# Performance work log

Measured on AMD Instinct MI355X. Metric: run time of the kernel, lower is better.

Reference implementation:

```python
"""Hybrid bidirectional encoder trunk, two layers, applied with shared weights to two request batches.

Inputs: x_prompt (BATCH, SEQ, D_MODEL), x_sample (DEC_BATCH, DEC_SEQ, D_MODEL), plus per-layer weights.
Outputs: (y_prompt (BATCH, SEQ, D_MODEL), y_sample (DEC_BATCH, DEC_SEQ, D_MODEL)).
Even layers: one combined input projection split into bidirectional gated linear attention (GLA, chunked,
low-rank decay gates, 4 heads) and FNet Fourier mixing (4 channel groups), concatenated into one output projection.
Odd layers: grouped-query softmax attention with QK RMS-norm and 2-D axial rotary positions, 128-query blocks.
Every layer is followed by a SwiGLU FFN; all sub-layers are pre-RMSNorm residual.
"""
import jax, jax.numpy as jnp
from jax import lax
import numpy as np

D_MODEL = 1024
BATCH = 8
SEQ = 4096
DEPTH = 2
DEC_BATCH = 8
DEC_SEQ = 2048

GRID_W = 64
NORM_EPS = 1e-6
GLA_HEADS = 4
GLA_DK = 64
GLA_DV = 128
GLA_RANK = 16
GLA_GATE_NORM = 16.0
GLA_CHUNK = 64
FNET_GROUPS = 4
FNET_GW = 128
ATTN_HEADS = 8
KV_HEADS = 2
HEAD_DIM = 128
ROPE_THETA = 10000.0
Q_BLOCK = 128
FFN_HIDDEN = -(-8 * D_MODEL // (3 * 256)) * 256
AB_IN = 2 * GLA_HEADS * GLA_DK + 2 * GLA_HEADS * GLA_DV + 2 * GLA_RANK + FNET_GROUPS * FNET_GW
AB_OUT = GLA_HEADS * GLA_DV + FNET_GROUPS * FNET_GW
C_IN = (ATTN_HEADS + 2 * KV_HEADS) * HEAD_DIM


def rms_norm(x, gain):
    xf = x.astype(jnp.float32)
    y = xf * lax.rsqrt(jnp.mean(xf * xf, axis=-1, keepdims=True) + NORM_EPS)
    return (y * gain.astype(jnp.float32)).astype(x.dtype)


def gla_direction(q, k, v, g):
    b_, s_, h_, dk = q.shape
    dv = v.shape[-1]
    n = s_ // GLA_CHUNK
    qc = q.reshape(b_, n, GLA_CHUNK, h_, dk)
    kc = k.reshape(b_, n, GLA_CHUNK, h_, dk)
    vc = v.reshape(b_, n, GLA_CHUNK, h_, dv)
    gc = g.reshape(b_, n, GLA_CHUNK, h_, dk)
    bcum = jnp.cumsum(gc, axis=2)
    q_in = qc * jnp.exp(bcum)
    k_in = kc * jnp.exp(-bcum)
    lower = jnp.tril(jnp.ones((GLA_CHUNK, GLA_CHUNK), dtype=bool))
    att = jnp.where(lower, jnp.einsum('bnihd,bnjhd->bnhij', q_in, k_in), 0.0)
    o_intra = jnp.einsum('bnhij,bnjhe->bnihe', att, vc)
    b_last = bcum[:, :, -1]
    d_state = jnp.einsum('bnjhd,bnjhe->bnhde', kc * jnp.exp(b_last[:, :, None] - bcum), vc)

    def step(state, inp):
        ds, dec = inp
        return dec[..., None] * state + ds, state

    init = jnp.zeros((b_, h_, dk, dv), jnp.float32)
    _, s_prev = lax.scan(step, init, (jnp.moveaxis(d_state, 1, 0), jnp.moveaxis(jnp.exp(b_last), 1, 0)))
    s_prev = jnp.moveaxis(s_prev, 0, 1)
    o_inter = jnp.einsum('bnihd,bnhde->bnihe', q_in, s_prev)
    return (o_intra + o_inter).reshape(b_, s_, h_, dv)


def ab_mixer(x, norm_g, w_in, up_f, bias_f, up_b, bias_b, out_g, w_out):
    b_, s_, _ = x.shape
    f32 = jnp.float32
    h = rms_norm(x, norm_g)
    sizes = [GLA_HEADS * GLA_DK, GLA_HEADS * GLA_DK, GLA_HEADS * GLA_DV, GLA_HEADS * GLA_DV, GLA_RANK, GLA_RANK]
    cuts = [int(c) for c in np.cumsum(sizes)]
    q, k, v, r, lf, lb, f = jnp.split(h @ w_in, cuts, axis=-1)
    q = q.astype(f32).reshape(b_, s_, GLA_HEADS, GLA_DK) * (GLA_DK ** -0.5)
    k = k.astype(f32).reshape(b_, s_, GLA_HEADS, GLA_DK)
    v = v.astype(f32).reshape(b_, s_, GLA_HEADS, GLA_DV)
    g_f = (jax.nn.log_sigmoid(lf.astype(f32) @ up_f.astype(f32) + bias_f.astype(f32)) / GLA_GATE_NORM).reshape(b_, s_, GLA_HEADS, GLA_DK)
    g_b = (jax.nn.log_sigmoid(lb.astype(f32) @ up_b.astype(f32) + bias_b.astype(f32)) / GLA_GATE_NORM).reshape(b_, s_, GLA_HEADS, GLA_DK)
    o_f = gla_direction(q, k, v, g_f)
    o_b = jnp.flip(gla_direction(jnp.flip(q, 1), jnp.flip(k, 1), jnp.flip(v, 1), jnp.flip(g_b, 1)), 1)
    o = rms_norm(o_f + o_b, out_g).reshape(b_, s_, GLA_HEADS * GLA_DV) * jax.nn.silu(r.astype(f32))
    fg = f.astype(f32).reshape(b_, s_, FNET_GROUPS, FNET_GW)
    fo = jnp.real(jnp.fft.fft2(fg, axes=(1, 3), norm='ortho')).reshape(b_, s_, FNET_GROUPS * FNET_GW)
    mixed = jnp.concatenate([o, fo], axis=-1).astype(x.dtype) @ w_out
    return x + mixed


def axial_angles(s_):
    rows = s_ // GRID_W
    row_idx = jnp.repeat(jnp.arange(rows), GRID_W).astype(jnp.float32)
    col_idx = jnp.tile(jnp.arange(GRID_W), rows).astype(jnp.float32)
    half = HEAD_DIM // 2
    inv = ROPE_THETA ** (-jnp.arange(0, half, 2, dtype=jnp.float32) / half)
    return row_idx[:, None] * inv[None, :], col_idx[:, None] * inv[None, :]


def rope_rotate(x, ang):
    m = ang.shape[-1]
    x1, x2 = x[..., :m], x[..., m:]
    c = jnp.cos(ang)[:, None, :]
    s = jnp.sin(ang)[:, None, :]
    return jnp.concatenate([x1 * c - x2 * s, x2 * c + x1 * s], axis=-1)


def apply_axial_rope(x, ang_row, ang_col):
    half = HEAD_DIM // 2
    xf = x.astype(jnp.float32)
    out = jnp.concatenate([rope_rotate(xf[..., :half], ang_row), rope_rotate(xf[..., half:], ang_col)], axis=-1)
    return out.astype(x.dtype)


def c_mixer(x, norm_g, w_in, qn_g, kn_g, w_out):
    b_, s_, _ = x.shape
    h = rms_norm(x, norm_g)
    q, k, v = jnp.split(h @ w_in, [ATTN_HEADS * HEAD_DIM, (ATTN_HEADS + KV_HEADS) * HEAD_DIM], axis=-1)
    q = rms_norm(q.reshape(b_, s_, ATTN_HEADS, HEAD_DIM), qn_g)
    k = rms_norm(k.reshape(b_, s_, KV_HEADS, HEAD_DIM), kn_g)
    v = v.reshape(b_, s_, KV_HEADS, HEAD_DIM)
    ang_row, ang_col = axial_angles(s_)
    q = apply_axial_rope(q, ang_row, ang_col)
    k = apply_axial_rope(k, ang_row, ang_col)
    group = ATTN_HEADS // KV_HEADS
    nblk = s_ // Q_BLOCK
    qb = jnp.moveaxis(q.reshape(b_, nblk, Q_BLOCK, KV_HEADS, group, HEAD_DIM), 1, 0)
    scale = HEAD_DIM ** -0.5

    def block(qblk):
        sc = jnp.einsum('bqkgd,bskd->bkgqs', qblk, k).astype(jnp.float32) * scale
        pr = jax.nn.softmax(sc, axis=-1).astype(v.dtype)
        return jnp.einsum('bkgqs,bskd->bqkgd', pr, v)

    o = lax.map(block, qb)
    o = jnp.moveaxis(o, 0, 1).reshape(b_, s_, ATTN_HEADS * HEAD_DIM)
    return x + o @ w_out


def swiglu_ffn(x, norm_g, w_gate, w_up, w_down):
    h = rms_norm(x, norm_g)
    return x + (jax.nn.silu(h @ w_gate) * (h @ w_up)) @ w_down


def trunk(x, ab_norm, ab_w_in, gla_up_f, gla_bias_f, gla_up_b, gla_bias_b, gla_out_norm, ab_w_out,
          c_norm, c_w_in, c_q_norm, c_k_norm, c_w_out, ffn_norm, ffn_w_gate, ffn_w_up, ffn_w_down):
    for i in range(DEPTH):
        j = i // 2
        if i % 2 == 0:
            x = ab_mixer(x, ab_norm[j], ab_w_in[j], gla_up_f[j], gla_bias_f[j], gla_up_b[j], gla_bias_b[j],
                         gla_out_norm[j], ab_w_out[j])
        else:
            x = c_mixer(x, c_norm[j], c_w_in[j], c_q_norm[j], c_k_norm[j], c_w_out[j])
        x = swiglu_ffn(x, ffn_norm[i], ffn_w_gate[i], ffn_w_up[i], ffn_w_down[i])
    return x


def setup_inputs(seed: int = 0) -> dict:
    key = jax.random.key(seed)
    ks = jax.random.split(key, 24)
    ne = (DEPTH + 1) // 2
    no = DEPTH // 2
    f32 = jnp.float32

    def nrm(k, shape, scale):
        return jax.random.normal(k, shape, f32) * scale

    def gain(k, shape):
        return 1.0 + 0.01 * jax.random.normal(k, shape, f32)

    return {
        'x_prompt': nrm(ks[0], (BATCH, SEQ, D_MODEL), 1.0),
        'x_sample': nrm(ks[1], (DEC_BATCH, DEC_SEQ, D_MODEL), 1.0),
        'ab_norm': gain(ks[2], (ne, D_MODEL)),
        'ab_w_in': nrm(ks[3], (ne, D_MODEL, AB_IN), D_MODEL ** -0.5),
        'gla_up_f': nrm(ks[4], (ne, GLA_RANK, GLA_HEADS * GLA_DK), GLA_RANK ** -0.5),
        'gla_bias_f': nrm(ks[5], (ne, GLA_HEADS * GLA_DK), 0.1),
        'gla_up_b': nrm(ks[6], (ne, GLA_RANK, GLA_HEADS * GLA_DK), GLA_RANK ** -0.5),
        'gla_bias_b': nrm(ks[7], (ne, GLA_HEADS * GLA_DK), 0.1),
        'gla_out_norm': gain(ks[8], (ne, GLA_DV)),
        'ab_w_out': nrm(ks[9], (ne, AB_OUT, D_MODEL), AB_OUT ** -0.5),
        'c_norm': gain(ks[10], (no, D_MODEL)),
        'c_w_in': nrm(ks[11], (no, D_MODEL, C_IN), D_MODEL ** -0.5),
        'c_q_norm': gain(ks[12], (no, HEAD_DIM)),
        'c_k_norm': gain(ks[13], (no, HEAD_DIM)),
        'c_w_out': nrm(ks[14], (no, ATTN_HEADS * HEAD_DIM, D_MODEL), (ATTN_HEADS * HEAD_DIM) ** -0.5),
        'ffn_norm': gain(ks[15], (DEPTH, D_MODEL)),
        'ffn_w_gate': nrm(ks[16], (DEPTH, D_MODEL, FFN_HIDDEN), D_MODEL ** -0.5),
        'ffn_w_up': nrm(ks[17], (DEPTH, D_MODEL, FFN_HIDDEN), D_MODEL ** -0.5),
        'ffn_w_down': nrm(ks[18], (DEPTH, FFN_HIDDEN, D_MODEL), FFN_HIDDEN ** -0.5),
    }


def reference(x_prompt, x_sample, ab_norm, ab_w_in, gla_up_f, gla_bias_f, gla_up_b, gla_bias_b, gla_out_norm,
              ab_w_out, c_norm, c_w_in, c_q_norm, c_k_norm, c_w_out, ffn_norm, ffn_w_gate, ffn_w_up, ffn_w_down):
    y_prompt = trunk(x_prompt, ab_norm, ab_w_in, gla_up_f, gla_bias_f, gla_up_b, gla_bias_b, gla_out_norm, ab_w_out,
                     c_norm, c_w_in, c_q_norm, c_k_norm, c_w_out, ffn_norm, ffn_w_gate, ffn_w_up, ffn_w_down)
    y_sample = trunk(x_sample, ab_norm, ab_w_in, gla_up_f, gla_bias_f, gla_up_b, gla_bias_b, gla_out_norm, ab_w_out,
                     c_norm, c_w_in, c_q_norm, c_k_norm, c_w_out, ffn_norm, ffn_w_gate, ffn_w_up, ffn_w_down)
    return (y_prompt, y_sample)
```

## Files before the change

### kernel.hip

```cpp
#include <hip/hip_runtime.h>
#include <hip/hip_cooperative_groups.h>
#include <cstdio>
#include <cstdint>
namespace cg = cooperative_groups;
#define DEVI __device__ __forceinline__
namespace pg8 {
#define PG8_LAS __attribute__((address_space(3)))
typedef unsigned short bf16_t;
typedef short bf16x8 __attribute__((ext_vector_type(8)));
typedef float f32x4 __attribute__((ext_vector_type(4)));
typedef unsigned u32x4 __attribute__((ext_vector_type(4)));
constexpr int BM = 256, BK = 64, HALF = 128, HTB = HALF * BK * 2  , STAGE_BYTES = 8 * HTB, NXCD = 8, WGM = 8;

__host__ __device__ __forceinline__ int lds_byte(int r, int c) { const int st = (r >> 4) * 2 + (c >> 5), rr = r & 15, cc = c & 31, ob = rr * 64 + cc * 2; return st * 1024 + (ob ^ (((ob >> 9) & 1) << 5)); }
__host__ __device__ __forceinline__ void stage_rc(int b, int& R, int& C) { const int st = b / 1024, sb = b % 1024, swz = sb ^ (((sb >> 9) & 1) << 5); R = (st >> 1) * 16 + swz / 64; C = (st & 1) * 32 + (swz % 64) / 2; }
__host__ __device__ __forceinline__ int perm32(int rho) { const int n = rho >> 4, i = rho & 15; return 8 * (i >> 2) + 4 * n + (i & 3); }

struct Unit { int pm, pn; };
struct Gemm { const bf16_t* A; const bf16_t* Bt; int M, N, K; };

struct StaticOrder {
    int nM, nN, nwg, G, c;
    __host__ __device__ void init(int M, int N, int G_, int c_) { nM = M / BM; nN = N / BM; nwg = nM * nN; G = G_; c = c_; }
    __host__ __device__ bool next(int i, Unit& u) const {
// ... 140 lines not shown
constexpr int TP = 32768, TS = 16384, TT = TP + TS, DM = 1024, FFH = 2816, SP = 4096, SS = 2048;
constexpr float EPS = 1e-6f;
constexpr size_t MiB = 1u << 20;
constexpr size_t WS_CTL = 0, CTL_BYTES = 64 * 1024;
constexpr size_t WS_ROPE = 1 * MiB;
constexpr size_t WS_W_AB1 = 2 * MiB;
constexpr size_t WS_W_FT = 6 * MiB;
constexpr size_t WS_W_ABO = 8 * MiB;
constexpr size_t WS_W_GU0 = 10 * MiB;
constexpr size_t WS_W_D0 = 21 * MiB;
constexpr size_t WS_W_QKV = 27 * MiB;
constexpr size_t WS_W_CO = 30 * MiB;
constexpr size_t WS_W_GU1 = 32 * MiB;
constexpr size_t WS_W_D1 = 43 * MiB;
constexpr size_t WS_DEC = 49 * MiB;
constexpr size_t WS_C4 = 51 * MiB, WS_S4 = 59 * MiB;
constexpr size_t WS_C2 = 67 * MiB, WS_S2 = 69 * MiB;
constexpr size_t WS_HM = 1 * MiB + 64 * 1024;
constexpr size_t WS_YMID = 1 * MiB + 128 * 1024;
constexpr size_t WS_PCP = 91 * MiB, WS_PSP = 107 * MiB;
constexpr size_t WS_PCS = 123 * MiB, WS_PSS = 131 * MiB;
constexpr size_t WS_SSQ = 1 * MiB + 256 * 1024;
constexpr size_t WS_XBA = 51 * MiB;
constexpr size_t WS_XBB = 147 * MiB;
constexpr size_t WS_H = WS_XBB;
constexpr size_t WS_BIG = 243 * MiB;
constexpr size_t WS_QKVR = WS_BIG;
constexpr size_t WS_G = WS_BIG + 144 * MiB;
constexpr size_t WS_FOLDF = WS_BIG;
constexpr size_t WS_FOLDG = WS_BIG + 4 * MiB;
constexpr size_t WS_ACT = WS_BIG;
constexpr size_t WS_Q = WS_BIG, WS_K = WS_BIG + 96 * MiB, WS_V = WS_BIG + 120 * MiB, WS_AO = WS_BIG + 144 * MiB;
constexpr size_t WS_END = WS_BIG + 264 * MiB;
constexpr size_t OUT_YTPC = 0, OUT_YTPS = 16 * MiB, OUT_YTSC = 32 * MiB, OUT_YTSS = 40 * MiB, OUT_HS = 96 * MiB, OUT_HD = 144 * MiB, OUT_DST = 96 * MiB;
constexpr int TF = 24576, TFP = 16384;

// ... 54 lines not shown
                    for (int j = 0; j < 4; ++j) { a[j] = silu(g0[j]) * u0[j]; b[j] = silu(g1[j]) * u1[j]; }
                    __builtin_nontemporal_store(pk8(a, b), (u32x4*)(O0 + (size_t)row * FFH + u.pn * 128 + cb));
                } else {
#pragma unroll
                    for (int bj = 0; bj < 2; ++bj) {
                        f32x4 v0 = acc[ai][bj][m][0] * rs, v1 = acc[ai][bj][m][1] * rs;
                        const int c = bj * 128 + cb;
                        if constexpr (MODE == EM_AB1) {
                            if (u.pn < 2) { __builtin_nontemporal_store(pk8(v0, v1), (u32x4*)(O0 + (size_t)u.pn * ((size_t)TT * 256) + (size_t)row * 256 + c)); }
                            else if (u.pn < 6) { __builtin_nontemporal_store(pk8(v0, v1), (u32x4*)(O0 + (size_t)(u.pn >> 1) * ((size_t)TT * 512) + (size_t)row * 512 + (u.pn & 1) * 256 + c)); }
                            else { const int dir = u.pn - 6;
                                const f32x4 b0 = ga[bj][0], b1 = ga[bj][1];
                                f32x4 a, b;
#pragma unroll
                                for (int j = 0; j < 4; ++j) { a[j] = logsig(v0[j] + b0[j]) * 0.0625f; b[j] = logsig(v1[j] + b1[j]) * 0.0625f; }
                                float* gp = F0 + (size_t)row * 512 + dir * 256 + c; __builtin_nontemporal_store(a, (f32x4*)gp); __builtin_nontemporal_store(b, (f32x4*)(gp + 4)); }
                        } else if constexpr (MODE == EM_AB1T) {
                            const int cc = row, part = cc >> 9, t0 = (u.pn - 96 * part) * 256;
                            bf16_t* dst;
                            if (t0 < TFP) { const int b = t0 >> 11, s = (t0 & 2047) + c; dst = O0 + (size_t)part * (4096 * 2048) + (size_t)(b * 512 + (cc & 511)) * 2048 + s; }
                            else { const int tt = t0 - TFP, b = tt >> 10, s = (tt & 1023) + c; dst = O1 + (size_t)part * (4096 * 1024) + (size_t)(b * 512 + (cc & 511)) * 1024 + s; }
                            __builtin_nontemporal_store(pk8(v0, v1), (u32x4*)dst);
                        } else if constexpr (MODE == EM_FNETP) {
                            __builtin_nontemporal_store(pk8(v0, v1), (u32x4*)(O0 + ((size_t)(u.pn >> 1) * 2048 + row) * 512 + (u.pn & 1) * 256 + c));
                        } else if constexpr (MODE == EM_FNETS) {
                            __builtin_nontemporal_store(pk8(v0, v1), (u32x4*)(O0 + ((size_t)(u.pn >> 1) * 1024 + row) * 512 + (u.pn & 1) * 256 + c));
                        } else if constexpr (MODE == EM_RESIN) {
                            const float* xp = (row < TP ? X0 + (size_t)row * 1024 : X1 + (size_t)(row - TP) * 1024) + u.pn * 256 + c;
                            const f32x4 x0 = *(const f32x4*)xp + v0, x1 = *(const f32x4*)(xp + 4) + v1;
                            ssq += (x0[0] * x0[0] + x0[1] * x0[1]) + (x0[2] * x0[2] + x0[3] * x0[3]) + (x1[0] * x1[0] + x1[1] * x1[1]) + (x1[2] * x1[2] + x1[3] * x1[3]);
                            __builtin_nontemporal_store(pk8(x0, x1), (u32x4*)(XBN + (size_t)row * 1024 + u.pn * 256 + c));
// ... 8 lines not shown
                            else { float* op = F0 + (size_t)row * 1024 + u.pn * 256 + c; __builtin_nontemporal_store(x0, (f32x4*)op); __builtin_nontemporal_store(x1, (f32x4*)(op + 4)); }
                        } else if constexpr (MODE == EM_QKV) {
                            bf16_t* dst;
                            if (u.pn < 4) dst = O0 + (size_t)row * 1024 + u.pn * 256 + c;
                            else if (u.pn == 4) dst = O1 + (size_t)row * 256 + c;
                            else dst = O2 + (size_t)row * 256 + c;
                            *(u32x4*)dst = pk8(v0, v1);
                        }
                    }
                    if constexpr (MODE == EM_RESIN || (MODE == EM_RES && NEXT)) { ssq += __shfl_xor(ssq, 16); ssq += __shfl_xor(ssq, 32); if (fq == 0) atomicAdd(SQO + row, ssq); }
                }
            }
    }
};

DEVI void p_fold(const float* win, const float* upf, const float* upb, bf16_t* WFT, bf16_t* WG, float* tab, int gw, int NGW, int lane) {
    if (threadIdx.x < 128) tab[threadIdx.x] = cospif((float)threadIdx.x * (1.f / 64.f));
    __syncthreads();
    for (int it = gw; it < 1024 * 16; it += NGW) {
        const int k = it >> 4, cb = it & 15, cc = cb * 64 + lane, part = cc >> 9, g = (cc >> 7) & 3, l = cc & 127;
        const float* wr = win + (size_t)k * 2080 + 1568 + g * 128;
        const int sh = part ? 96 : 0;
        float acc = 0.f;
#pragma unroll 8
        for (int w = 0; w < 128; ++w) acc += wr[w] * tab[(w * l + sh) & 127];
        WFT[(size_t)cc * 1024 + k] = f2bf(acc);
    }
    for (int it = gw; it < 1024 * 8; it += NGW) {
        const int k = it >> 3, nb = it & 7, n = nb * 64 + lane, dir = n >> 8, nn = n & 255;
        const float* wr = win + (size_t)k * 2080 + 1536 + dir * 16;
        const float* up = dir ? upb : upf;
        float acc = 0.f;
#pragma unroll
        for (int r = 0; r < 16; ++r) acc += wr[r] * up[r * 256 + nn];
        WG[(size_t)n * 1024 + k] = f2bf(acc);
    }
    __syncthreads();
}
DEVI void p_dft(bf16_t* C, bf16_t* Sn, int S, int logS, int gt, int NGT) {
    const int lri = logS - 4;
    const long total = (long)(S / 2) << lri;
    const float nrm = rsqrtf((float)S * 128.f), xs = 2.f / (float)S;
    for (long it = gt; it < 2 * total; it += NGT) {
        const int part = it >= total; const long i2 = part ? it - total : it;
        const int k = (int)(i2 >> lri), s0 = (int)(i2 & ((1 << lri) - 1)) * 8;
        float v[8];
#pragma unroll
        for (int j = 0; j < 8; ++j) { const int idx = (k * (s0 + j)) & (S - 1); const float x = (float)idx * xs; v[j] = (part ? sinpif(x) : cospif(x)) * nrm; }
        u32x4 w; w.x = pk2(v[0], v[1]); w.y = pk2(v[2], v[3]); w.z = pk2(v[4], v[5]); w.w = pk2(v[6], v[7]);
        *(u32x4*)((part ? Sn : C) + (size_t)k * (S / 2) + s0) = w;
// ... 54 lines not shown
        const int ra = tb + j, rb = pair ? tb + S - j : ra;
        const f32x4* xa = (const f32x4*)(ra < TP ? x_p + (size_t)ra * DM : x_s + (size_t)(ra - TP) * DM) + lane;
        const f32x4* xb = (const f32x4*)(rb < TP ? x_p + (size_t)rb * DM : x_s + (size_t)(rb - TP) * DM) + lane;
        f32x4 va[4], vb[4]; float sa = 0.f, sb = 0.f;
#pragma unroll
        for (int t = 0; t < 4; ++t) { va[t] = xa[64 * t]; vb[t] = xb[64 * t]; }
#pragma unroll
        for (int t = 0; t < 4; ++t) { sa += (va[t].x * va[t].x + va[t].y * va[t].y) + (va[t].z * va[t].z + va[t].w * va[t].w); sb += (vb[t].x * vb[t].x + vb[t].y * vb[t].y) + (vb[t].z * vb[t].z + vb[t].w * vb[t].w); }
        sa = wave_sum(sa); sb = wave_sum(sb);
        const float rsa = rsqrtf(sa * (1.f / DM) + EPS), rsb = pair ? rsqrtf(sb * (1.f / DM) + EPS) : 0.f;
        if (lane == 0) { SQ[ra] = sa; if (pair) SQ[rb] = sb; }
        u32x2* oa = (u32x2*)(XB + (size_t)ra * DM) + lane; u32x2* ob = (u32x2*)(XB + (size_t)rb * DM) + lane;
        u32x2* os = (u32x2*)((j == S / 2 ? HM + (size_t)q * DM : HS + (size_t)(tfb + j) * DM)) + lane; u32x2* od = (u32x2*)(HD + (size_t)(tfb + (j == S / 2 ? 0 : j)) * DM) + lane;
#pragma unroll
        for (int t = 0; t < 4; ++t) { const f32x4 ga = va[t] * gv[t], gb = vb[t] * gv[t];
            u32x2 w; w.x = pk2(ga.x, ga.y); w.y = pk2(ga.z, ga.w); oa[64 * t] = w;
            if (pair) { w.x = pk2(gb.x, gb.y); w.y = pk2(gb.z, gb.w); ob[64 * t] = w; }
            const f32x4 ha = ga * rsa, hb = gb * rsb;
            w.x = pk2(ha.x + hb.x, ha.y + hb.y); w.y = pk2(ha.z + hb.z, ha.w + hb.w); os[64 * t] = w;
            if (j != S / 2) { w.x = pk2(ha.x - hb.x, ha.y - hb.y); w.y = pk2(ha.z - hb.z, ha.w - hb.w); od[64 * t] = w; } }
    }
}
DEVI void p_norm(const float* src0, const float* src1, const float* gain, bf16_t* H, float* SQ, int gw, int NGW, int lane) {
    f32x4 gv[4];
#pragma unroll
    for (int j = 0; j < 4; ++j) gv[j] = *((const f32x4*)gain + lane + 64 * j);
    for (int m = gw; m < TT; m += NGW) {
        const f32x4* xr = (const f32x4*)(m < TP ? src0 + (size_t)m * DM : src1 + (size_t)(m - TP) * DM) + lane;
        f32x4 v[4]; float s = 0.f;
#pragma unroll
        for (int j = 0; j < 4; ++j) { v[j] = xr[64 * j]; s += (v[j].x * v[j].x + v[j].y * v[j].y) + (v[j].z * v[j].z + v[j].w * v[j].w); }
        const float rstd = 1.f; { const float tot = wave_sum(s); if (lane == 0) SQ[m] = tot; }
// ... 19 lines not shown
    const int kb = r / nblk, nb = r - kb * nblk, n0 = nb * 32;
    int d0 = drow + n0;
    if (MAP == 1) d0 = (n0 >> 7) * 256 + (n0 & 127);
    if (MAP == 2) d0 = (n0 >> 7) * 256 + 128 + (n0 & 127);
    tr_item(W, ld, col0, WT, K, d0, scale, kg, scr, kb * 64, n0, lane);
    return true;
}

constexpr int GP = 144;
constexpr int L_QF = 0, L_QB = 9216, L_KF = 18432, L_KB = 27648, L_VT = 36864, L_ATF = 55296, L_ATB = 64512, L_SPF = 73728, L_SPB = 92160, L_SEG = 110592;
constexpr int L_KDF = 0, L_KDB = 9216;
DEVI int crow(int r, int hi) { return (r & 3) + 8 * (r >> 2) + 4 * hi; }
DEVI bf16x8 ldf(const unsigned char* base, int row, int ks, int hi) { return *(const bf16x8*)(base + row * GP + ks * 32 + hi * 16); }

#define LBAR() do { asm volatile("s_waitcnt lgkmcnt(0)" ::: "memory"); __builtin_amdgcn_s_barrier(); asm volatile("" ::: "memory"); } while (0)
struct GlaLd { float gf[8], gb[8]; bf16_t qh[8], kh[8], vh[16]; };
template <bool FULL> DEVI void gla_load(GlaLd& L, int item, const bf16_t* QKVR, const float* G, const bf16_t* DST, int tid) {
    const int n = item >> 2, h = item & 3, tok0 = n * 64, d = tid & 63, sg = tid >> 6, e = tid & 127, s4 = tid >> 7;
#pragma unroll
    for (int i = 0; i < 8; ++i) { const float* p = G + (size_t)(tok0 + 8 * sg + i) * 512 + h * 64 + d; L.gf[i] = p[0]; L.gb[i] = p[256]; }
#pragma unroll
    for (int i = 0; i < 8; ++i) { const bf16_t* tr = QKVR + (size_t)(tok0 + 8 * sg + i) * 256 + h * 64 + d; if (FULL) L.qh[i] = tr[0]; L.kh[i] = tr[(size_t)TT * 256]; }
#pragma unroll
    for (int i = 0; i < 16; ++i) L.vh[i] = QKVR[(size_t)TT * 512 + (size_t)(tok0 + 16 * s4 + i) * 512 + h * 128 + e];
}
DEVI void gla_prefix(const GlaLd& L, float* SEG, int tid, float (&bF)[8], float (&bB)[8], float& totF, float& totB) {
    const int d = tid & 63, sg = tid >> 6;
    bF[0] = L.gf[0];
#pragma unroll
    for (int i = 1; i < 8; ++i) bF[i] = bF[i - 1] + L.gf[i];
    bB[7] = L.gb[7];
#pragma unroll
    for (int i = 6; i >= 0; --i) bB[i] = bB[i + 1] + L.gb[i];
    SEG[sg * 64 + d] = bF[7]; SEG[512 + sg * 64 + d] = bB[0];
    LBAR();
    float offF = 0.f, offB = 0.f; totF = 0.f; totB = 0.f;
#pragma unroll
    for (int s = 0; s < 8; ++s) { const float a = SEG[s * 64 + d], b = SEG[512 + s * 64 + d]; totF += a; totB += b; if (s < sg) offF += a; if (s > sg) offB += b; }
#pragma unroll
    for (int i = 0; i < 8; ++i) { bF[i] += offF; bB[i] += offB; }
}
DEVI void gla_stage_vt(const GlaLd& L, unsigned char* VT, int tid) {
    const int e = tid & 127, s4 = tid >> 7;
    unsigned w[8];
#pragma unroll
    for (int i = 0; i < 8; ++i) w[i] = (unsigned)L.vh[2 * i] | ((unsigned)L.vh[2 * i + 1] << 16);
    u32x4 a = {w[0], w[1], w[2], w[3]}, b = {w[4], w[5], w[6], w[7]};
    *(u32x4*)(VT + e * GP + s4 * 32) = a; *(u32x4*)(VT + e * GP + s4 * 32 + 16) = b;
// ... 402 lines not shown
            Epi<EM_RES, true> E{nullptr, nullptr, nullptr, nullptr, nullptr, nullptr, nullptr, nullptr, nullptr, SSQP(2), (bf16_t*)(ws + WS_XBA), nullptr};
            pg8::gemm_phase<Epi<EM_RES, true>, pg8::StaticOrder, true, true>(lds3, g, S, E);
        } else {
            Epi<EM_RES> E{nullptr, nullptr, nullptr, out, nullptr, nullptr, nullptr, nullptr, nullptr, nullptr, (bf16_t*)(ws + WS_XBA), nullptr};
            pg8::gemm_phase<Epi<EM_RES>, pg8::StaticOrder, true, true>(lds3, g, S, E); } } }
}

__global__ void __launch_bounds__(512, 2) mega_fwd(Args a_unused) {
    extern __shared__ __attribute__((aligned(16))) unsigned char lds[];
    LAS3 unsigned char* lds3 = (LAS3 unsigned char*)lds;
    { if (threadIdx.x < 32) ((LAS3 unsigned*)(lds3 + MISC_OFF))[threadIdx.x] = 0u;
      __syncthreads();
      CArgsP ap0 = (CArgsP)__builtin_amdgcn_kernarg_segment_ptr();
      (void)xcd_barrier_post((unsigned*)(ap0->ws + WS_CTL) + CW_BAR, (volatile LAS3 unsigned*)(lds3 + MISC_OFF)); }
    { PHASE_VARS
      REP(0) if (PH(0)) p_fold(ap->in[3], ap->in[4], ap->in[6], (bf16_t*)(ws + WS_W_FT), (bf16_t*)(ws + WS_W_AB1) + (size_t)1536 * 1024, (float*)lds, gw, NGW, lane);
      REP(0) if (PH(1)) { p_dft((bf16_t*)(ws + WS_C4), (bf16_t*)(ws + WS_S4), 4096, 12, gt, NGT); p_dft((bf16_t*)(ws + WS_C2), (bf16_t*)(ws + WS_S2), 2048, 11, gt, NGT); }
      if (gt < 2048) { const int idx = gt >> 5, i = gt & 31; const float inv = powf(10000.f, -(float)(2 * i) * (1.f / 64.f)); const float ang = (float)idx * inv;
          ((float2*)(ws + WS_ROPE))[gt] = make_float2((float)cos((double)ang), (float)sin((double)ang)); }
      for (int i = gt; i < 3 * TT; i += NGT) SSQP(1)[i] = 0.f;
      REP(0) if (PH(2)) p_prep_fold(ap->in[0], ap->in[1], ap->in[2], (bf16_t*)(ws + WS_XBB), SSQP(0), (bf16_t*)((unsigned char*)out + OUT_HS), (bf16_t*)((unsigned char*)out + OUT_HD), (bf16_t*)(ws + WS_HM), gw, NGW, lane); }
    __syncthreads();
    { PHASE_VARS
      REP(3) if (PH(3)) { float* scr = (float*)(lds + wave * 16384);
      const float* win = ap->in[3];
      for (int it = gw; it < 11008; it += NGW) { int r = it;
          if (tr_mat<0>(r, win, 2080, 0, 1024, 256, (bf16_t*)(ws + WS_W_AB1), 0, 0.125f, scr, lane)) continue;
          if (tr_mat<0>(r, win, 2080, 256, 1024, 1280, (bf16_t*)(ws + WS_W_AB1), 256, 1.f, scr, lane)) continue;
          if (tr_mat<0>(r, ap->in[9], 1024, 0, 1024, 1024, (bf16_t*)(ws + WS_W_ABO), 0, 1.f, scr, lane)) continue;
          if (tr_mat<1>(r, ap->in[16], FFH, 0, 1024, FFH, (bf16_t*)(ws + WS_W_GU0), 0, 1.f, scr, lane, ap->in[15])) continue;
          if (tr_mat<2>(r, ap->in[17], FFH, 0, 1024, FFH, (bf16_t*)(ws + WS_W_GU0), 0, 1.f, scr, lane, ap->in[15])) continue;
          if (tr_mat<0>(r, ap->in[18], 1024, 0, FFH, 1024, (bf16_t*)(ws + WS_W_D0), 0, 1.f, scr, lane)) continue;
          if (tr_mat<0>(r, ap->in[11], 1536, 0, 1024, 1536, (bf16_t*)(ws + WS_W_QKV), 0, 1.f, scr, lane, ap->in[10])) continue;
          if (tr_mat<0>(r, ap->in[14], 1024, 0, 1024, 1024, (bf16_t*)(ws + WS_W_CO), 0, 1.f, scr, lane)) continue;
          if (tr_mat<1>(r, ap->in[16] + (size_t)1024 * FFH, FFH, 0, 1024, FFH, (bf16_t*)(ws + WS_W_GU1), 0, 1.f, scr, lane, ap->in[15] + 1024)) continue;
          if (tr_mat<2>(r, ap->in[17] + (size_t)1024 * FFH, FFH, 0, 1024, FFH, (bf16_t*)(ws + WS_W_GU1), 0, 1.f, scr, lane, ap->in[15] + 1024)) continue;
          if (tr_mat<0>(r, ap->in[18] + (size_t)1024 * FFH, 1024, 0, FFH, 1024, (bf16_t*)(ws + WS_W_D1), 0, 1.f, scr, lane)) continue;
      } } }
    GRID_SYNC_CG();
    { PHASE_VARS
      REP(4) if (PH(4)) { pg8::Gemm g{(const bf16_t*)(ws + WS_XBB), (const bf16_t*)(ws + WS_W_AB1), TT, 2048, 1024}; RotOrder S; S.S.init(TT, 2048, G, bx);
        Epi<EM_AB1> E{(bf16_t*)(ws + WS_QKVR), nullptr, nullptr, (float*)(ws + WS_G), nullptr, nullptr, ap->in[5], ap->in[7], SSQP(0), nullptr, nullptr, nullptr};
        pg8::gemm_phase<Epi<EM_AB1>, RotOrder, true, true>(lds3, g, S, E); } }
    { PHASE_VARS
      REP(5) if (PH(5)) { pg8::Gemm g{(const bf16_t*)(ws + WS_W_FT), (const bf16_t*)((unsigned char*)out + OUT_HS), 1024, 2 * TF, 1024}; FoldOrder S{G, (bx + G / 2) % G};
        Epi<EM_AB1T> E{(bf16_t*)((unsigned char*)out + OUT_YTPC), (bf16_t*)((unsigned char*)out + OUT_YTSC), nullptr, nullptr, nullptr, nullptr, nullptr, nullptr, nullptr, nullptr, nullptr, nullptr};
        pg8::gemm_phase<Epi<EM_AB1T>, FoldOrder, true, true>(lds3, g, S, E); } }
    GRID_SYNC();
    { PHASE_VARS
      REP(6) if (PH(6)) { pg8::Gemm g{(const bf16_t*)(ws + WS_C4), (const bf16_t*)((unsigned char*)out + OUT_YTPC), 2048, 4096, 2048}; pg8::StaticOrder S; S.init(2048, 4096, G, bx);
        Epi<EM_FNETP> E{(bf16_t*)(ws + WS_PCP), nullptr, nullptr, nullptr, nullptr, nullptr, nullptr, nullptr, nullptr, nullptr, nullptr, nullptr};
        pg8::gemm_phase<Epi<EM_FNETP>, pg8::StaticOrder, true, true>(lds3, g, S, E); } }
    { PHASE_VARS
      REP(6) if (PH(6)) { pg8::Gemm g{(const bf16_t*)(ws + WS_S4), (const bf16_t*)((unsigned char*)out + OUT_YTPS), 2048, 4096, 2048}; pg8::StaticOrder S; S.init(2048, 4096, G, (bx + G / 2) % G);
        Epi<EM_FNETP> E{(bf16_t*)(ws + WS_PSP), nullptr, nullptr, nullptr, nullptr, nullptr, nullptr, nullptr, nullptr, nullptr, nullptr, nullptr};
        pg8::gemm_phase<Epi<EM_FNETP>, pg8::StaticOrder, true, true>(lds3, g, S, E); } }
    { PHASE_VARS
      REP(6) if (PH(7)) { pg8::Gemm g{(const bf16_t*)(ws + WS_C2), (const bf16_t*)((unsigned char*)out + OUT_YTSC), 1024, 4096, 1024}; pg8::StaticOrder S; S.init(1024, 4096, G, (bx + G / 2) % G);
        Epi<EM_FNETS> E{(bf16_t*)(ws + WS_PCS), nullptr, nullptr, nullptr, nullptr, nullptr, nullptr, nullptr, nullptr, nullptr, nullptr, nullptr};
        pg8::gemm_phase<Epi<EM_FNETS>, pg8::StaticOrder, true, true>(lds3, g, S, E); } }
    { PHASE_VARS
      REP(6) if (PH(7)) { pg8::Gemm g{(const bf16_t*)(ws + WS_S2), (const bf16_t*)((unsigned char*)out + OUT_YTSS), 1024, 4096, 1024}; pg8::StaticOrder S; S.init(1024, 4096, G, (bx + G / 4) % G);
        Epi<EM_FNETS> E{(bf16_t*)(ws + WS_PSS), nullptr, nullptr, nullptr, nullptr, nullptr, nullptr, nullptr, nullptr, nullptr, nullptr, nullptr};
        pg8::gemm_phase<Epi<EM_FNETS>, pg8::StaticOrder, true, true>(lds3, g, S, E); } }
    { PHASE_VARS
      REP(8) if (PH(8)) { const int half = G / 2;
        const bf16_t* QKVR = (const bf16_t*)(ws + WS_QKVR); const float* Gb = (const float*)(ws + WS_G); bf16_t* DST = (bf16_t*)((unsigned char*)out + OUT_DST); float* DEC = (float*)(ws + WS_DEC);
        const int first = bx < half ? bx : 1920 + bx - half, last = bx < half ? 1920 : 3072;
        GlaLd A; gla_load<false>(A, first, QKVR, Gb, DST, tid);
        for (int item = first; item < last; item += half) { GlaLd B; const int nx = item + half < last ? item + half : item;
            gla_load<false>(B, nx, QKVR, Gb, DST, tid);
            gla_a_item(A, item, DST, DEC, lds, tid, wave, lane); A = B; } }
      p_ymid((const bf16_t*)(ws + WS_HM), (const bf16_t*)(ws + WS_W_FT), (float*)(ws + WS_YMID), gw, NGW, lane); }
    GRID_SYNC();
    { PHASE_VARS
      if (PH(9)) for (int g2 = gt; g2 < 131072; g2 += NGT) p_scan((bf16_t*)((unsigned char*)out + OUT_DST), (const float*)(ws + WS_DEC), g2);
      p_fcombine((const bf16_t*)(ws + WS_PCP), (const bf16_t*)(ws + WS_PSP), (const float*)(ws + WS_YMID), H, 0, 4096, 11, gt, NGT);
      p_fcombine((const bf16_t*)(ws + WS_PCS), (const bf16_t*)(ws + WS_PSS), (const float*)(ws + WS_YMID) + 8 * 512, H, TP, 2048, 10, gt, NGT);
      p_fmid((const bf16_t*)((unsigned char*)out + OUT_YTPC), (const float*)(ws + WS_YMID), H, 0, 4096, gw, NGW, lane);
      p_fmid((const bf16_t*)((unsigned char*)out + OUT_YTSC), (const float*)(ws + WS_YMID) + 8 * 512, H, TP, 2048, gw, NGW, lane); }
    GRID_SYNC();
    { PHASE_VARS
      REP(10) if (PH(10)) { const bf16_t* QKVR = (const bf16_t*)(ws + WS_QKVR); const float* Gb = (const float*)(ws + WS_G); const bf16_t* DST = (const bf16_t*)((unsigned char*)out + OUT_DST);
        GlaLd A; gla_load<true>(A, bx, QKVR, Gb, DST, tid);
        for (int item = bx; item < 3072; item += G) { GlaLd B; const int nx = item + G < 3072 ? item + G : item;
            gla_load<true>(B, nx, QKVR, Gb, DST, tid);
            gla_c_item(A, item, QKVR, DST, ap->in[8], H, lds, tid, wave, lane); A = B; } } }
    GRID_SYNC();
    { PHASE_VARS
      if (PH(11)) { pg8::Gemm g{H, (const bf16_t*)(ws + WS_W_ABO), TT, 1024, 1024}; pg8::StaticOrder S; S.init(TT, 1024, G, bx);
        Epi<EM_RESIN, true> E{nullptr, nullptr, nullptr, nullptr, ap->in[0], ap->in[1], nullptr, nullptr, nullptr, SSQP(1), (bf16_t*)(ws + WS_XBA), nullptr};
        pg8::gemm_phase<Epi<EM_RESIN, true>, pg8::StaticOrder, true, true>(lds3, g, S, E); } }
    GRID_SYNC();
    ffn_block<0>(lds3);
    GRID_SYNC();
    { PHASE_VARS
      if (PH(13)) { pg8::Gemm g{(const bf16_t*)(ws + WS_XBA), (const bf16_t*)(ws + WS_W_QKV), TT, 1536, 1024}; pg8::StaticOrder S; S.init(TT, 1536, G, bx);
        Epi<EM_QKV> E{(bf16_t*)(ws + WS_Q), (bf16_t*)(ws + WS_K), (bf16_t*)(ws + WS_V), nullptr, nullptr, nullptr, nullptr, nullptr, SSQP(2), nullptr, nullptr, nullptr};
        pg8::gemm_phase<Epi<EM_QKV>, pg8::StaticOrder, true, true>(lds3, g, S, E); } }
    GRID_SYNC();
    { PHASE_VARS
      if (PH(14)) p_qkrope((bf16_t*)(ws + WS_Q), (bf16_t*)(ws + WS_K), ap->in[12], ap->in[13], (const float2*)(ws + WS_ROPE), gw, NGW, lane); }
    GRID_SYNC();
    { PHASE_VARS
      if (PH(15)) { const int vx = bx & 7, vi = bx >> 3;
        bf16_t* Qb = (bf16_t*)(ws + WS_Q); bf16_t* Kb = (bf16_t*)(ws + WS_K); bf16_t* Vb = (bf16_t*)(ws + WS_V); bf16_t* AO = (bf16_t*)(ws + WS_AO);
        for (int i6 = 0; i6 < (PROBE_ATTN ? 12 : 6); ++i6) { const int i = i6 % 6;
// ... 38 lines not shown
```

Measured before the change: 3.623 ms.

## Store GLA gates in bf16, fold norm gain into gate weights, reuse bf16 residual

The decay-gate output of the first projection is now written and read as bf16 instead of fp32, which halves that traffic in the GLA phases. The RMSNorm gain is folded into the low-rank gate weights and the transposed input weights, so the prep phase can write unscaled normalized activations into the XBA buffer. The output projection then adds its residual from that bf16 buffer instead of re-reading fp32 inputs. Several scratch buffers are moved into the output region and high workspace to free space, at the cost of reduced gate and residual precision.

Measured after the change: 3.591 ms, median of 2. About the same (-0.9%).

```diff
diff --git a/kernel.hip b/kernel.hip
--- a/kernel.hip
+++ b/kernel.hip
@@ -178,12 +178,12 @@
 constexpr size_t WS_W_GU1 = 32 * MiB;
 constexpr size_t WS_W_D1 = 43 * MiB;
 constexpr size_t WS_DEC = 49 * MiB;
-constexpr size_t WS_C4 = 51 * MiB, WS_S4 = 59 * MiB;
-constexpr size_t WS_C2 = 67 * MiB, WS_S2 = 69 * MiB;
+constexpr size_t WS_C4 = 435 * MiB, WS_S4 = 443 * MiB;
+constexpr size_t WS_C2 = 451 * MiB, WS_S2 = 453 * MiB;
 constexpr size_t WS_HM = 1 * MiB + 64 * 1024;
 constexpr size_t WS_YMID = 1 * MiB + 128 * 1024;
-constexpr size_t WS_PCP = 91 * MiB, WS_PSP = 107 * MiB;
-constexpr size_t WS_PCS = 123 * MiB, WS_PSS = 131 * MiB;
+constexpr size_t OUT_PCP = 48 * MiB, OUT_PSP = 64 * MiB;
+constexpr size_t OUT_PCS = 80 * MiB, OUT_PSS = 88 * MiB;
 constexpr size_t WS_SSQ = 1 * MiB + 256 * 1024;
 constexpr size_t WS_XBA = 51 * MiB;
 constexpr size_t WS_XBB = 147 * MiB;
@@ -268,7 +268,7 @@
                                 f32x4 a, b;
 #pragma unroll
                                 for (int j = 0; j < 4; ++j) { a[j] = logsig(v0[j] + b0[j]) * 0.0625f; b[j] = logsig(v1[j] + b1[j]) * 0.0625f; }
-                                float* gp = F0 + (size_t)row * 512 + dir * 256 + c; __builtin_nontemporal_store(a, (f32x4*)gp); __builtin_nontemporal_store(b, (f32x4*)(gp + 4)); }
+                                __builtin_nontemporal_store(pk8(a, b), (u32x4*)(O1 + (size_t)row * 512 + dir * 256 + c)); }
                         } else if constexpr (MODE == EM_AB1T) {
                             const int cc = row, part = cc >> 9, t0 = (u.pn - 96 * part) * 256;
                             bf16_t* dst;
@@ -307,7 +307,7 @@
     }
 };
 
-DEVI void p_fold(const float* win, const float* upf, const float* upb, bf16_t* WFT, bf16_t* WG, float* tab, int gw, int NGW, int lane) {
+DEVI void p_fold(const float* win, const float* upf, const float* upb, const float* g0, bf16_t* WFT, bf16_t* WG, float* tab, int gw, int NGW, int lane) {
     if (threadIdx.x < 128) tab[threadIdx.x] = cospif((float)threadIdx.x * (1.f / 64.f));
     __syncthreads();
     for (int it = gw; it < 1024 * 16; it += NGW) {
@@ -326,7 +326,7 @@
         float acc = 0.f;
 #pragma unroll
         for (int r = 0; r < 16; ++r) acc += wr[r] * up[r * 256 + nn];
-        WG[(size_t)n * 1024 + k] = f2bf(acc);
+        WG[(size_t)n * 1024 + k] = f2bf(acc * g0[k]);
     }
     __syncthreads();
 }
@@ -411,8 +411,8 @@
         u32x2* os = (u32x2*)((j == S / 2 ? HM + (size_t)q * DM : HS + (size_t)(tfb + j) * DM)) + lane; u32x2* od = (u32x2*)(HD + (size_t)(tfb + (j == S / 2 ? 0 : j)) * DM) + lane;
 #pragma unroll
         for (int t = 0; t < 4; ++t) { const f32x4 ga = va[t] * gv[t], gb = vb[t] * gv[t];
-            u32x2 w; w.x = pk2(ga.x, ga.y); w.y = pk2(ga.z, ga.w); oa[64 * t] = w;
-            if (pair) { w.x = pk2(gb.x, gb.y); w.y = pk2(gb.z, gb.w); ob[64 * t] = w; }
+            u32x2 w; w.x = pk2(va[t].x, va[t].y); w.y = pk2(va[t].z, va[t].w); oa[64 * t] = w;
+            if (pair) { w.x = pk2(vb[t].x, vb[t].y); w.y = pk2(vb[t].z, vb[t].w); ob[64 * t] = w; }
             const f32x4 ha = ga * rsa, hb = gb * rsb;
             w.x = pk2(ha.x + hb.x, ha.y + hb.y); w.y = pk2(ha.z + hb.z, ha.w + hb.w); os[64 * t] = w;
             if (j != S / 2) { w.x = pk2(ha.x - hb.x, ha.y - hb.y); w.y = pk2(ha.z - hb.z, ha.w - hb.w); od[64 * t] = w; } }
@@ -462,11 +462,11 @@
 DEVI bf16x8 ldf(const unsigned char* base, int row, int ks, int hi) { return *(const bf16x8*)(base + row * GP + ks * 32 + hi * 16); }
 
 #define LBAR() do { asm volatile("s_waitcnt lgkmcnt(0)" ::: "memory"); __builtin_amdgcn_s_barrier(); asm volatile("" ::: "memory"); } while (0)
-struct GlaLd { float gf[8], gb[8]; bf16_t qh[8], kh[8], vh[16]; };
-template <bool FULL> DEVI void gla_load(GlaLd& L, int item, const bf16_t* QKVR, const float* G, const bf16_t* DST, int tid) {
+struct GlaLd { bf16_t gf[8], gb[8], qh[8], kh[8], vh[16]; };
+template <bool FULL> DEVI void gla_load(GlaLd& L, int item, const bf16_t* QKVR, const bf16_t* G, const bf16_t* DST, int tid) {
     const int n = item >> 2, h = item & 3, tok0 = n * 64, d = tid & 63, sg = tid >> 6, e = tid & 127, s4 = tid >> 7;
 #pragma unroll
-    for (int i = 0; i < 8; ++i) { const float* p = G + (size_t)(tok0 + 8 * sg + i) * 512 + h * 64 + d; L.gf[i] = p[0]; L.gb[i] = p[256]; }
+    for (int i = 0; i < 8; ++i) { const bf16_t* p = G + (size_t)(tok0 + 8 * sg + i) * 512 + h * 64 + d; L.gf[i] = p[0]; L.gb[i] = p[256]; }
 #pragma unroll
     for (int i = 0; i < 8; ++i) { const bf16_t* tr = QKVR + (size_t)(tok0 + 8 * sg + i) * 256 + h * 64 + d; if (FULL) L.qh[i] = tr[0]; L.kh[i] = tr[(size_t)TT * 256]; }
 #pragma unroll
@@ -474,12 +474,12 @@
 }
 DEVI void gla_prefix(const GlaLd& L, float* SEG, int tid, float (&bF)[8], float (&bB)[8], float& totF, float& totB) {
     const int d = tid & 63, sg = tid >> 6;
-    bF[0] = L.gf[0];
-#pragma unroll
-    for (int i = 1; i < 8; ++i) bF[i] = bF[i - 1] + L.gf[i];
-    bB[7] = L.gb[7];
-#pragma unroll
-    for (int i = 6; i >= 0; --i) bB[i] = bB[i + 1] + L.gb[i];
+    bF[0] = bf2f(L.gf[0]);
+#pragma unroll
+    for (int i = 1; i < 8; ++i) bF[i] = bF[i - 1] + bf2f(L.gf[i]);
+    bB[7] = bf2f(L.gb[7]);
+#pragma unroll
+    for (int i = 6; i >= 0; --i) bB[i] = bB[i + 1] + bf2f(L.gb[i]);
     SEG[sg * 64 + d] = bF[7]; SEG[512 + sg * 64 + d] = bB[0];
     LBAR();
     float offF = 0.f, offB = 0.f; totF = 0.f; totB = 0.f;
@@ -912,19 +912,19 @@
       CArgsP ap0 = (CArgsP)__builtin_amdgcn_kernarg_segment_ptr();
       (void)xcd_barrier_post((unsigned*)(ap0->ws + WS_CTL) + CW_BAR, (volatile LAS3 unsigned*)(lds3 + MISC_OFF)); }
     { PHASE_VARS
-      REP(0) if (PH(0)) p_fold(ap->in[3], ap->in[4], ap->in[6], (bf16_t*)(ws + WS_W_FT), (bf16_t*)(ws + WS_W_AB1) + (size_t)1536 * 1024, (float*)lds, gw, NGW, lane);
+      REP(0) if (PH(0)) p_fold(ap->in[3], ap->in[4], ap->in[6], ap->in[2], (bf16_t*)(ws + WS_W_FT), (bf16_t*)(ws + WS_W_AB1) + (size_t)1536 * 1024, (float*)lds, gw, NGW, lane);
       REP(0) if (PH(1)) { p_dft((bf16_t*)(ws + WS_C4), (bf16_t*)(ws + WS_S4), 4096, 12, gt, NGT); p_dft((bf16_t*)(ws + WS_C2), (bf16_t*)(ws + WS_S2), 2048, 11, gt, NGT); }
       if (gt < 2048) { const int idx = gt >> 5, i = gt & 31; const float inv = powf(10000.f, -(float)(2 * i) * (1.f / 64.f)); const float ang = (float)idx * inv;
           ((float2*)(ws + WS_ROPE))[gt] = make_float2((float)cos((double)ang), (float)sin((double)ang)); }
       for (int i = gt; i < 3 * TT; i += NGT) SSQP(1)[i] = 0.f;
-      REP(0) if (PH(2)) p_prep_fold(ap->in[0], ap->in[1], ap->in[2], (bf16_t*)(ws + WS_XBB), SSQP(0), (bf16_t*)((unsigned char*)out + OUT_HS), (bf16_t*)((unsigned char*)out + OUT_HD), (bf16_t*)(ws + WS_HM), gw, NGW, lane); }
+      REP(0) if (PH(2)) p_prep_fold(ap->in[0], ap->in[1], ap->in[2], (bf16_t*)(ws + WS_XBA), SSQP(0), (bf16_t*)((unsigned char*)out + OUT_HS), (bf16_t*)((unsigned char*)out + OUT_HD), (bf16_t*)(ws + WS_HM), gw, NGW, lane); }
     __syncthreads();
     { PHASE_VARS
       REP(3) if (PH(3)) { float* scr = (float*)(lds + wave * 16384);
       const float* win = ap->in[3];
       for (int it = gw; it < 11008; it += NGW) { int r = it;
-          if (tr_mat<0>(r, win, 2080, 0, 1024, 256, (bf16_t*)(ws + WS_W_AB1), 0, 0.125f, scr, lane)) continue;
-          if (tr_mat<0>(r, win, 2080, 256, 1024, 1280, (bf16_t*)(ws + WS_W_AB1), 256, 1.f, scr, lane)) continue;
+          if (tr_mat<0>(r, win, 2080, 0, 1024, 256, (bf16_t*)(ws + WS_W_AB1), 0, 0.125f, scr, lane, ap->in[2])) continue;
+          if (tr_mat<0>(r, win, 2080, 256, 1024, 1280, (bf16_t*)(ws + WS_W_AB1), 256, 1.f, scr, lane, ap->in[2])) continue;
           if (tr_mat<0>(r, ap->in[9], 1024, 0, 1024, 1024, (bf16_t*)(ws + WS_W_ABO), 0, 1.f, scr, lane)) continue;
           if (tr_mat<1>(r, ap->in[16], FFH, 0, 1024, FFH, (bf16_t*)(ws + WS_W_GU0), 0, 1.f, scr, lane, ap->in[15])) continue;
           if (tr_mat<2>(r, ap->in[17], FFH, 0, 1024, FFH, (bf16_t*)(ws + WS_W_GU0), 0, 1.f, scr, lane, ap->in[15])) continue;
@@ -937,8 +937,8 @@
       } } }
     GRID_SYNC_CG();
     { PHASE_VARS
-      REP(4) if (PH(4)) { pg8::Gemm g{(const bf16_t*)(ws + WS_XBB), (const bf16_t*)(ws + WS_W_AB1), TT, 2048, 1024}; RotOrder S; S.S.init(TT, 2048, G, bx);
-        Epi<EM_AB1> E{(bf16_t*)(ws + WS_QKVR), nullptr, nullptr, (float*)(ws + WS_G), nullptr, nullptr, ap->in[5], ap->in[7], SSQP(0), nullptr, nullptr, nullptr};
+      REP(4) if (PH(4)) { pg8::Gemm g{(const bf16_t*)(ws + WS_XBA), (const bf16_t*)(ws + WS_W_AB1), TT, 2048, 1024}; RotOrder S; S.S.init(TT, 2048, G, bx);
+        Epi<EM_AB1> E{(bf16_t*)(ws + WS_QKVR), (bf16_t*)(ws + WS_G), nullptr, nullptr, nullptr, nullptr, ap->in[5], ap->in[7], SSQP(0), nullptr, nullptr, nullptr};
         pg8::gemm_phase<Epi<EM_AB1>, RotOrder, true, true>(lds3, g, S, E); } }
     { PHASE_VARS
       REP(5) if (PH(5)) { pg8::Gemm g{(const bf16_t*)(ws + WS_W_FT), (const bf16_t*)((unsigned char*)out + OUT_HS), 1024, 2 * TF, 1024}; FoldOrder S{G, (bx + G / 2) % G};
@@ -947,23 +947,23 @@
     GRID_SYNC();
     { PHASE_VARS
       REP(6) if (PH(6)) { pg8::Gemm g{(const bf16_t*)(ws + WS_C4), (const bf16_t*)((unsigned char*)out + OUT_YTPC), 2048, 4096, 2048}; pg8::StaticOrder S; S.init(2048, 4096, G, bx);
-        Epi<EM_FNETP> E{(bf16_t*)(ws + WS_PCP), nullptr, nullptr, nullptr, nullptr, nullptr, nullptr, nullptr, nullptr, nullptr, nullptr, nullptr};
+        Epi<EM_FNETP> E{(bf16_t*)((unsigned char*)out + OUT_PCP), nullptr, nullptr, nullptr, nullptr, nullptr, nullptr, nullptr, nullptr, nullptr, nullptr, nullptr};
         pg8::gemm_phase<Epi<EM_FNETP>, pg8::StaticOrder, true, true>(lds3, g, S, E); } }
     { PHASE_VARS
       REP(6) if (PH(6)) { pg8::Gemm g{(const bf16_t*)(ws + WS_S4), (const bf16_t*)((unsigned char*)out + OUT_YTPS), 2048, 4096, 2048}; pg8::StaticOrder S; S.init(2048, 4096, G, (bx + G / 2) % G);
-        Epi<EM_FNETP> E{(bf16_t*)(ws + WS_PSP), nullptr, nullptr, nullptr, nullptr, nullptr, nullptr, nullptr, nullptr, nullptr, nullptr, nullptr};
+        Epi<EM_FNETP> E{(bf16_t*)((unsigned char*)out + OUT_PSP), nullptr, nullptr, nullptr, nullptr, nullptr, nullptr, nullptr, nullptr, nullptr, nullptr, nullptr};
         pg8::gemm_phase<Epi<EM_FNETP>, pg8::StaticOrder, true, true>(lds3, g, S, E); } }
     { PHASE_VARS
       REP(6) if (PH(7)) { pg8::Gemm g{(const bf16_t*)(ws + WS_C2), (const bf16_t*)((unsigned char*)out + OUT_YTSC), 1024, 4096, 1024}; pg8::StaticOrder S; S.init(1024, 4096, G, (bx + G / 2) % G);
-        Epi<EM_FNETS> E{(bf16_t*)(ws + WS_PCS), nullptr, nullptr, nullptr, nullptr, nullptr, nullptr, nullptr, nullptr, nullptr, nullptr, nullptr};
+        Epi<EM_FNETS> E{(bf16_t*)((unsigned char*)out + OUT_PCS), nullptr, nullptr, nullptr, nullptr, nullptr, nullptr, nullptr, nullptr, nullptr, nullptr, nullptr};
         pg8::gemm_phase<Epi<EM_FNETS>, pg8::StaticOrder, true, true>(lds3, g, S, E); } }
     { PHASE_VARS
       REP(6) if (PH(7)) { pg8::Gemm g{(const bf16_t*)(ws + WS_S2), (const bf16_t*)((unsigned char*)out + OUT_YTSS), 1024, 4096, 1024}; pg8::StaticOrder S; S.init(1024, 4096, G, (bx + G / 4) % G);
-        Epi<EM_FNETS> E{(bf16_t*)(ws + WS_PSS), nullptr, nullptr, nullptr, nullptr, nullptr, nullptr, nullptr, nullptr, nullptr, nullptr, nullptr};
+        Epi<EM_FNETS> E{(bf16_t*)((unsigned char*)out + OUT_PSS), nullptr, nullptr, nullptr, nullptr, nullptr, nullptr, nullptr, nullptr, nullptr, nullptr, nullptr};
         pg8::gemm_phase<Epi<EM_FNETS>, pg8::StaticOrder, true, true>(lds3, g, S, E); } }
     { PHASE_VARS
       REP(8) if (PH(8)) { const int half = G / 2;
-        const bf16_t* QKVR = (const bf16_t*)(ws + WS_QKVR); const float* Gb = (const float*)(ws + WS_G); bf16_t* DST = (bf16_t*)((unsigned char*)out + OUT_DST); float* DEC = (float*)(ws + WS_DEC);
+        const bf16_t* QKVR = (const bf16_t*)(ws + WS_QKVR); const bf16_t* Gb = (const bf16_t*)(ws + WS_G); bf16_t* DST = (bf16_t*)((unsigned char*)out + OUT_DST); float* DEC = (float*)(ws + WS_DEC);
         const int first = bx < half ? bx : 1920 + bx - half, last = bx < half ? 1920 : 3072;
         GlaLd A; gla_load<false>(A, first, QKVR, Gb, DST, tid);
         for (int item = first; item < last; item += half) { GlaLd B; const int nx = item + half < last ? item + half : item;
@@ -973,13 +973,13 @@
     GRID_SYNC();
     { PHASE_VARS
       if (PH(9)) for (int g2 = gt; g2 < 131072; g2 += NGT) p_scan((bf16_t*)((unsigned char*)out + OUT_DST), (const float*)(ws + WS_DEC), g2);
-      p_fcombine((const bf16_t*)(ws + WS_PCP), (const bf16_t*)(ws + WS_PSP), (const float*)(ws + WS_YMID), H, 0, 4096, 11, gt, NGT);
-      p_fcombine((const bf16_t*)(ws + WS_PCS), (const bf16_t*)(ws + WS_PSS), (const float*)(ws + WS_YMID) + 8 * 512, H, TP, 2048, 10, gt, NGT);
+      p_fcombine((const bf16_t*)((unsigned char*)out + OUT_PCP), (const bf16_t*)((unsigned char*)out + OUT_PSP), (const float*)(ws + WS_YMID), H, 0, 4096, 11, gt, NGT);
+      p_fcombine((const bf16_t*)((unsigned char*)out + OUT_PCS), (const bf16_t*)((unsigned char*)out + OUT_PSS), (const float*)(ws + WS_YMID) + 8 * 512, H, TP, 2048, 10, gt, NGT);
       p_fmid((const bf16_t*)((unsigned char*)out + OUT_YTPC), (const float*)(ws + WS_YMID), H, 0, 4096, gw, NGW, lane);
       p_fmid((const bf16_t*)((unsigned char*)out + OUT_YTSC), (const float*)(ws + WS_YMID) + 8 * 512, H, TP, 2048, gw, NGW, lane); }
     GRID_SYNC();
     { PHASE_VARS
-      REP(10) if (PH(10)) { const bf16_t* QKVR = (const bf16_t*)(ws + WS_QKVR); const float* Gb = (const float*)(ws + WS_G); const bf16_t* DST = (const bf16_t*)((unsigned char*)out + OUT_DST);
+      REP(10) if (PH(10)) { const bf16_t* QKVR = (const bf16_t*)(ws + WS_QKVR); const bf16_t* Gb = (const bf16_t*)(ws + WS_G); const bf16_t* DST = (const bf16_t*)((unsigned char*)out + OUT_DST);
         GlaLd A; gla_load<true>(A, bx, QKVR, Gb, DST, tid);
         for (int item = bx; item < 3072; item += G) { GlaLd B; const int nx = item + G < 3072 ? item + G : item;
             gla_load<true>(B, nx, QKVR, Gb, DST, tid);
@@ -987,8 +987,8 @@
     GRID_SYNC();
     { PHASE_VARS
       if (PH(11)) { pg8::Gemm g{H, (const bf16_t*)(ws + WS_W_ABO), TT, 1024, 1024}; pg8::StaticOrder S; S.init(TT, 1024, G, bx);
-        Epi<EM_RESIN, true> E{nullptr, nullptr, nullptr, nullptr, ap->in[0], ap->in[1], nullptr, nullptr, nullptr, SSQP(1), (bf16_t*)(ws + WS_XBA), nullptr};
-        pg8::gemm_phase<Epi<EM_RESIN, true>, pg8::StaticOrder, true, true>(lds3, g, S, E); } }
+        Epi<EM_RES, true> E{nullptr, nullptr, nullptr, nullptr, nullptr, nullptr, nullptr, nullptr, nullptr, SSQP(1), (bf16_t*)(ws + WS_XBA), nullptr};
+        pg8::gemm_phase<Epi<EM_RES, true>, pg8::StaticOrder, true, true>(lds3, g, S, E); } }
     GRID_SYNC();
     ffn_block<0>(lds3);
     GRID_SYNC();
```
